# Kernel optimization log

Hardware: AMD Instinct MI355X
Metric: run time of the kernel (lower is better)

## Reference

```python
"""Two-layer interleaved hybrid trunk for a chunk-streaming encoder.

Layer i uses token mixer (i mod 2): 0 -> HGRN2 gated linear recurrence with state
expansion (chunkwise form), 1 -> FoX forgetting attention (softmax attention with a
cumulative log-forget-gate bias, swept in 128-query blocks). Each layer is
    x <- x + W_out( mixer(RMSNorm(x)) * silu(gate) )
where the layer's single combined input projection produces all mixer streams plus
the SiLU gate path (Mamba-style widened branch, no separate channel mixer).
A final RMSNorm is applied to the residual stream.

Inputs:
  x          (BATCH, SEQ, D_MODEL)
  norm_w     (DEPTH, D_MODEL)                pre-norm gains
  w_in_a     (N_A, D_MODEL, 4*D_INNER)       HGRN2 [q | f | i | gate]
  lb_logits  (N_A+1, HGRN_KEY)               forget lower-bound logits (shared across HGRN2 layers)
  o_norm_a   (N_A, D_INNER)                  HGRN2 per-head output RMSNorm gains
  w_out_a    (N_A, D_INNER, D_MODEL)
  w_in_b     (N_B, D_MODEL, 4*D_INNER+N_HEADS) FoX [q | k | v | gate | forget logits]
  b_f        (N_B, N_HEADS)                  FoX forget-gate biases
  w_out_b    (N_B, D_INNER, D_MODEL)
  final_norm (D_MODEL,)
Output: (BATCH, SEQ, D_MODEL)
"""
import math
import jax, jax.numpy as jnp
from jax import lax

D_MODEL = 4096
BATCH = 2
SEQ = 4096
DEPTH = 2

CHUNK = 64
N_MIXERS = 2
EXPAND = 2
D_INNER = EXPAND * D_MODEL
HEAD_DIM = 128
N_HEADS = D_INNER // HEAD_DIM
HGRN_EXPAND = 128
HGRN_KEY = N_HEADS * HGRN_EXPAND
HGRN_BLOCK = CHUNK // 4
Q_BLOCK = 2 * CHUNK
N_A = (DEPTH + 1) // 2
N_B = DEPTH // 2
EPS = 1e-6


def rms_norm(x, w):
    xf = x.astype(jnp.float32)
    y = xf * lax.rsqrt(jnp.mean(xf * xf, axis=-1, keepdims=True) + EPS)
    return (y * w.astype(jnp.float32)).astype(x.dtype)


def hgrn2_chunkwise(q, k, v, log_f):
    """S_t = diag(f_t) S_{t-1} + k_t outer v_t ; o_t = S_t^T q_t, computed blockwise.
    q, k, log_f: (B,S,H,DK) float32; v: (B,S,H,DV) float32 -> (B,S,H,DV)."""
    B, S, H, DK = q.shape
    DV = v.shape[-1]
    L = HGRN_BLOCK
    N = S // L

    def to_blocks(t):
        return t.reshape(B, N, L, H, t.shape[-1]).transpose(1, 0, 3, 2, 4)

    qb, kb, vb, gb = (to_blocks(t) for t in (q, k, v, log_f))
    mask = jnp.tril(jnp.ones((L, L), dtype=bool))

    def step(state, xs):
        qc, kc, vc, gc = xs
        G = jnp.cumsum(gc, axis=-2)
        q_dec = qc * jnp.exp(G)
        k_inv = kc * jnp.exp(-G)
        scores = jnp.where(mask, jnp.einsum('bhtd,bhsd->bhts', q_dec, k_inv), 0.0)
        o = (jnp.einsum('bhts,bhsv->bhtv', scores, vc)
             + jnp.einsum('bhtd,bhdv->bhtv', q_dec, state))
        G_last = G[:, :, -1:, :]
        k_end = kc * jnp.exp(G_last - G)
        state = (jnp.exp(G_last[:, :, 0, :])[..., None] * state
                 + jnp.einsum('bhsd,bhsv->bhdv', k_end, vc))
        return state, o

    state0 = jnp.zeros((B, H, DK, DV), jnp.float32)
    _, o = lax.scan(step, state0, (qb, kb, vb, gb))
    return o.transpose(1, 0, 3, 2, 4).reshape(B, S, H, DV)


def hgrn2_mixer(h, w_in, o_norm, lb):
    """h: (B,S,D) -> gated branch output (B,S,D_INNER). lb: (HGRN_KEY,) lower bound."""
    B, S, _ = h.shape
    proj = jnp.einsum('bsd,de->bse', h, w_in)
    q, f, i, gate = jnp.split(proj, 4, axis=-1)
    forget = lb + (1.0 - lb) * jax.nn.sigmoid(f.astype(jnp.float32))
    k = 1.0 - forget
    log_f = jnp.log(forget)
    qh = jax.nn.silu(q.astype(jnp.float32)).reshape(B, S, N_HEADS, HGRN_EXPAND)
    kh = k.reshape(B, S, N_HEADS, HGRN_EXPAND)
    gh = log_f.reshape(B, S, N_HEADS, HGRN_EXPAND)
    vh = i.astype(jnp.float32).reshape(B, S, N_HEADS, HEAD_DIM)
    o = hgrn2_chunkwise(qh, kh, vh, gh)
    o = o * lax.rsqrt(jnp.mean(o * o, axis=-1, keepdims=True) + EPS)
    o = o.reshape(B, S, D_INNER) * o_norm.astype(jnp.float32)
    return (o * jax.nn.silu(gate.astype(jnp.float32))).astype(h.dtype)


def fox_mixer(h, w_in, b_f):
    """Forgetting attention: logit[t,s] = q_t.k_s/sqrt(d) + c_t - c_s, s <= t,
    c = cumsum(log sigmoid(w_f.x + b_f)). h: (B,S,D) -> (B,S,D_INNER)."""
    B, S, _ = h.shape
    proj = jnp.einsum('bsd,de->bse', h, w_in)
    q, k, v, gate = jnp.split(proj[..., :4 * D_INNER], 4, axis=-1)
    f_logit = proj[..., 4 * D_INNER:].astype(jnp.float32) + b_f.astype(jnp.float32)
    c = jnp.cumsum(jax.nn.log_sigmoid(f_logit), axis=1).transpose(0, 2, 1)
    qh = q.reshape(B, S, N_HEADS, HEAD_DIM)
    kh = k.reshape(B, S, N_HEADS, HEAD_DIM)
    vh = v.reshape(B, S, N_HEADS, HEAD_DIM)
    scale = 1.0 / math.sqrt(HEAD_DIM)
    outs = []
    for start in range(0, S, Q_BLOCK):
        end = start + Q_BLOCK
        logits = jnp.einsum('bqhd,bkhd->bhqk', qh[:, start:end], kh[:, :end]).astype(jnp.float32) * scale
        logits = logits + c[:, :, start:end, None] - c[:, :, None, :end]
        q_pos = start + jnp.arange(Q_BLOCK)[:, None]
        k_pos = jnp.arange(end)[None, :]
        logits = jnp.where(q_pos >= k_pos, logits, -jnp.inf)
        p = jax.nn.softmax(logits, axis=-1)
        outs.append(jnp.einsum('bhqk,bkhd->bqhd', p.astype(vh.dtype), vh[:, :end]))
    o = jnp.concatenate(outs, axis=1).reshape(B, S, D_INNER)
    return (o.astype(jnp.float32) * jax.nn.silu(gate.astype(jnp.float32))).astype(h.dtype)


def setup_inputs(seed: int = 0) -> dict:
    key = jax.random.key(seed)
    ks = jax.random.split(key, 12)
    f32 = jnp.float32
    x = jax.random.normal(ks[0], (BATCH, SEQ, D_MODEL), f32)
    norm_w = 1.0 + 0.02 * jax.random.normal(ks[1], (DEPTH, D_MODEL), f32)
    w_in_a = jax.random.normal(ks[2], (N_A, D_MODEL, 4 * D_INNER), f32) * D_MODEL ** -0.5
    lb_logits = 0.5 * jax.random.normal(ks[3], (N_A + 1, HGRN_KEY), f32)
    o_norm_a = 1.0 + 0.02 * jax.random.normal(ks[4], (N_A, D_INNER), f32)
    w_out_a = jax.random.normal(ks[5], (N_A, D_INNER, D_MODEL), f32) * D_INNER ** -0.5
    w_in_b = jax.random.normal(ks[6], (N_B, D_MODEL, 4 * D_INNER + N_HEADS), f32) * D_MODEL ** -0.5
    b_f = jax.random.uniform(ks[7], (N_B, N_HEADS), f32, 1.0, 4.0)
    w_out_b = jax.random.normal(ks[8], (N_B, D_INNER, D_MODEL), f32) * D_INNER ** -0.5
    final_norm = 1.0 + 0.02 * jax.random.normal(ks[9], (D_MODEL,), f32)
    return {"x": x, "norm_w": norm_w, "w_in_a": w_in_a, "lb_logits": lb_logits,
            "o_norm_a": o_norm_a, "w_out_a": w_out_a, "w_in_b": w_in_b, "b_f": b_f,
            "w_out_b": w_out_b, "final_norm": final_norm}


def reference(x, norm_w, w_in_a, lb_logits, o_norm_a, w_out_a, w_in_b, b_f, w_out_b, final_norm):
    lower_bounds = jnp.cumsum(jax.nn.softmax(lb_logits.astype(jnp.float32), axis=0), axis=0)
    for i in range(DEPTH):
        h = rms_norm(x, norm_w[i])
        j = i // N_MIXERS
        if i % N_MIXERS == 0:
            y = hgrn2_mixer(h, w_in_a[j], o_norm_a[j], lower_bounds[j])
            x = x + jnp.einsum('bse,ed->bsd', y, w_out_a[j])
        else:
            y = fox_mixer(h, w_in_b[j], b_f[j])
            x = x + jnp.einsum('bse,ed->bsd', y, w_out_b[j])
    return rms_norm(x, final_norm)
```

## Files before the change

### kernel.hip

```cpp
#include <hip/hip_runtime.h>
#include <cstdio>
#include <cstdint>

constexpr int NB = 2, SEQ = 4096, D = 4096, DI = 8192, NH = 64, HD = 128;
constexpr int M = NB * SEQ;
constexpr int LDP = 4 * DI;
constexpr int NWB = 4 * DI + NH;
constexpr float EPS = 1e-6f;
namespace pg8 {
#define PG8_LAS __attribute__((address_space(3)))
typedef unsigned short bf16_t;
typedef short bf16x8 __attribute__((ext_vector_type(8)));
typedef float f32x4 __attribute__((ext_vector_type(4)));
typedef unsigned u32x4 __attribute__((ext_vector_type(4)));
constexpr int BM = 256, BK = 64, HALF = 128, HTB = HALF * BK * 2  , STAGE_BYTES = 8 * HTB, NXCD = 8, WGM = 8;

__host__ __device__ __forceinline__ int lds_byte(int r, int c) { const int st = (r >> 4) * 2 + (c >> 5), rr = r & 15, cc = c & 31, ob = rr * 64 + cc * 2; return st * 1024 + (ob ^ (((ob >> 9) & 1) << 5)); }
__host__ __device__ __forceinline__ void stage_rc(int b, int& R, int& C) { const int st = b / 1024, sb = b % 1024, swz = sb ^ (((sb >> 9) & 1) << 5); R = (st >> 1) * 16 + swz / 64; C = (st & 1) * 32 + (swz % 64) / 2; }
__host__ __device__ __forceinline__ int perm32(int rho) { const int n = rho >> 4, i = rho & 15; return 8 * (i >> 2) + 4 * n + (i & 3); }

struct Unit { int pm, pn; };
struct Gemm { const bf16_t* A; const bf16_t* Bt; int M, N, K, pad; };

struct StaticOrder {
    int nM, nN, nwg, G, c;
    __host__ __device__ void init(int M, int N, int G_, int c_) { nM = M / BM; nN = N / BM; nwg = nM * nN; G = G_; c = c_; }
    __host__ __device__ bool next(int i, Unit& u) const {
        const long L = (long)i * G + c; if (L >= nwg) return false;
        int wgid = (int)L; { const int q = nwg / NXCD, r = nwg % NXCD, xcd = wgid % NXCD, off = wgid / NXCD; wgid = (xcd < r ? xcd * (q + 1) : r * (q + 1) + (xcd - r) * q) + off; }
        const int nig = WGM * nN, gid = wgid / nig, fm = gid * WGM, gsz = (nM - fm) < WGM ? (nM - fm) : WGM;
        u.pm = fm + ((wgid % nig) % gsz); u.pn = (wgid % nig) / gsz; return true;
    }
    __device__ __forceinline__ void a_ready(const Unit&) const {}
    __device__ __forceinline__ void done(const Unit&) const {}
};

typedef float f32x2_t __attribute__((ext_vector_type(2)));
typedef __bf16 bf16x2_t __attribute__((ext_vector_type(2)));
__device__ __forceinline__ unsigned cvt_pk_bf16(float lo, float hi) { f32x2_t v = {lo, hi}; bf16x2_t b = __builtin_convertvector(v, bf16x2_t); return __builtin_bit_cast(unsigned, b); }
__device__ __forceinline__ float silu_f(float x) { return x * __builtin_amdgcn_rcpf(1.0f + __builtin_amdgcn_exp2f(-1.4426950408889634f * x)); }

template <int LAYER> struct EpiAct {
    static constexpr bool PERM = true, AFTER_DRAIN = false;
    bf16_t* O; const float* lbl; int ldc, pad;
    __device__ __forceinline__ void operator()(const f32x4 (&acc)[2][2][4][2], const Unit& u, int wr, int wc, int fr, int fq) const {
        const int sec = u.pn >> 5;
        const int row0 = u.pm * BM + wr * 64 + fr, col0 = u.pn * BM + wc * 32 + 8 * fq;
        const int mode = (LAYER == 0) ? ((sec == 0 || sec == 3) ? 1 : (sec == 1 ? 2 : 0)) : (sec == 3 ? 1 : 0);
        const int rb = row0 >> 12, rs = row0 & 4095, hh = (2 * u.pn) & 63;
        bf16_t* hm = O + ((size_t)((sec * 2 + rb) * 64 + hh) * 4096 + rs) * 128 + wc * 32 + 8 * fq;
        if (mode == 2) {
            float lb[2][8], om[2][8];
#pragma unroll
            for (int bj = 0; bj < 2; ++bj) { const int c = col0 + bj * HALF - 8192;
                const f32x4 a0 = *(const f32x4*)(lbl + c), a1 = *(const f32x4*)(lbl + c + 4), b0 = *(const f32x4*)(lbl + 8192 + c), b1 = *(const f32x4*)(lbl + 8192 + c + 4);
#pragma unroll
                for (int e = 0; e < 4; ++e) { const float x0 = __builtin_amdgcn_rcpf(1.0f + __builtin_amdgcn_exp2f(1.4426950408889634f * (b0[e] - a0[e]))), x1 = __builtin_amdgcn_rcpf(1.0f + __builtin_amdgcn_exp2f(1.4426950408889634f * (b1[e] - a1[e])));
                    lb[bj][e] = x0; om[bj][e] = 1.0f - x0; lb[bj][4 + e] = x1; om[bj][4 + e] = 1.0f - x1; } }
#pragma unroll
            for (int ai = 0; ai < 2; ++ai)
#pragma unroll
                for (int m = 0; m < 4; ++m) { bf16_t* rowp = hm + (size_t)(ai * HALF + m * 16) * 128;
#pragma unroll
                    for (int bj = 0; bj < 2; ++bj) { float v[8];
#pragma unroll
                        for (int e = 0; e < 8; ++e) { const float f = acc[ai][bj][m][e >> 2][e & 3];
                            const float sg = __builtin_amdgcn_rcpf(1.0f + __builtin_amdgcn_exp2f(-1.4426950408889634f * f));
                            v[e] = __builtin_amdgcn_logf(lb[bj][e] + om[bj][e] * sg); }
                        u32x4 w; w.x = cvt_pk_bf16(v[0], v[1]); w.y = cvt_pk_bf16(v[2], v[3]); w.z = cvt_pk_bf16(v[4], v[5]); w.w = cvt_pk_bf16(v[6], v[7]);
                        *(u32x4*)(rowp + (size_t)bj * (4096 * 128)) = w; } }
        } else if (mode == 1) {
#pragma unroll
            for (int ai = 0; ai < 2; ++ai)
#pragma unroll
                for (int m = 0; m < 4; ++m) { bf16_t* rowp = hm + (size_t)(ai * HALF + m * 16) * 128;
#pragma unroll
                    for (int bj = 0; bj < 2; ++bj) { float v[8];
#pragma unroll
                        for (int e = 0; e < 8; ++e) v[e] = silu_f(acc[ai][bj][m][e >> 2][e & 3]);
                        u32x4 w; w.x = cvt_pk_bf16(v[0], v[1]); w.y = cvt_pk_bf16(v[2], v[3]); w.z = cvt_pk_bf16(v[4], v[5]); w.w = cvt_pk_bf16(v[6], v[7]);
                        *(u32x4*)(rowp + (size_t)bj * (4096 * 128)) = w; } }
        } else {
#pragma unroll
            for (int ai = 0; ai < 2; ++ai)
#pragma unroll
                for (int m = 0; m < 4; ++m) { bf16_t* rowp = hm + (size_t)(ai * HALF + m * 16) * 128;
#pragma unroll
                    for (int bj = 0; bj < 2; ++bj) { const f32x4 v0 = acc[ai][bj][m][0], v1 = acc[ai][bj][m][1];
                        u32x4 w; w.x = cvt_pk_bf16(v0[0], v0[1]); w.y = cvt_pk_bf16(v0[2], v0[3]); w.z = cvt_pk_bf16(v1[0], v1[1]); w.w = cvt_pk_bf16(v1[2], v1[3]);
                        *(u32x4*)(rowp + (size_t)bj * (4096 * 128)) = w; } }
        }
    }
};
#ifndef EPIRES_FENCE
#define EPIRES_FENCE 0
#endif
struct EpiNull { static constexpr bool PERM = true, AFTER_DRAIN = false; int a, b;
    __device__ __forceinline__ void operator()(const f32x4 (&acc)[2][2][4][2], const Unit& u, int wr, int wc, int fr, int fq) const {
#pragma unroll
        for (int ai = 0; ai < 2; ++ai)
#pragma unroll
            for (int bj = 0; bj < 2; ++bj)
#pragma unroll
                for (int m = 0; m < 4; ++m) asm volatile("" :: "v"(acc[ai][bj][m][0]), "v"(acc[ai][bj][m][1])); } };
struct EpiRes {
    static constexpr bool PERM = false, AFTER_DRAIN = false;
    const float* base; float* out; int ldc, pad;
    __device__ __forceinline__ void operator()(const f32x4 (&acc)[2][2][4][2], const Unit& u, int wr, int wc, int fr, int fq) const {
        const int row0 = u.pm * BM + wr * 64 + fr, col0 = u.pn * BM + wc * 32 + 4 * fq;
#pragma unroll
        for (int ai = 0; ai < 2; ++ai)
#pragma unroll
            for (int m = 0; m < 4; ++m) { const size_t off = (size_t)(row0 + ai * HALF + m * 16) * ldc + col0;
#pragma unroll
                for (int bj = 0; bj < 2; ++bj)
#pragma unroll
                    for (int n = 0; n < 2; ++n) { const f32x4 bs = *(const f32x4*)(base + off + bj * HALF + n * 16); *(f32x4*)(out + off + bj * HALF + n * 16) = bs + acc[ai][bj][m][n]; }
                if (EPIRES_FENCE) asm volatile("" ::: "memory"); }
    }
};
template <class Epi, class Sched, bool ALIGN_EPI = false, bool SP2 = false>
__device__ __forceinline__ void gemm_phase(PG8_LAS unsigned char* lds, const Gemm g, const Sched& S, const Epi& E) {
    const int tid = threadIdx.x, wid = __builtin_amdgcn_readfirstlane(tid >> 6), lane = tid & 63, wr = wid >> 2, wc = wid & 3, fr = lane & 15, fq = lane >> 4;
    const int K = g.K, nt = K / BK;
    unsigned voffA[2], voffB[2];
#pragma unroll
    for (int i = 0; i < 2; ++i) { int R, C; stage_rc(tid * 16 + i * 8192, R, C); const int Rb = Epi::PERM ? ((R & ~31) + perm32(R & 31)) : R;
        voffA[i] = (unsigned)(R * K + C) * 2u; voffB[i] = (unsigned)(Rb * K + C) * 2u; }
    const size_t kstep = (size_t)(BK * 2);
    const size_t hstep = (size_t)HALF * K * 2;
    const size_t tstep = 2 * hstep;
    const unsigned ldsw = (unsigned)wid * 1024u;
    const int aoff = lds_byte(wr * 64 + fr, fq * 8), boff = lds_byte(wc * 32 + fr, fq * 8);
#define PG8_SA(b, h) (((b) * 2 + (h)) * HTB)
#define PG8_SB(b, h) ((4 + (b) * 2 + (h)) * HTB)
#define PG8_STAGE(bufoff, gbase, voff) do { _Pragma("unroll") for (int _i = 0; _i < 2; ++_i) \
        __builtin_amdgcn_global_load_lds((const unsigned*)((const char*)(gbase) + (voff)[_i]), (PG8_LAS unsigned*)(lds + (bufoff) + ldsw + _i * 8192), 16, 0, 0); } while (0)
#define PG8_LDA(dst, b, h) do { _Pragma("unroll") for (int m = 0; m < 4; ++m) _Pragma("unroll") for (int k = 0; k < 2; ++k) dst[m][k] = *(const PG8_LAS bf16x8*)(lds + PG8_SA(b, h) + aoff + m * 2048 + k * 1024); } while (0)
#define PG8_LDB(dst, b, h) do { _Pragma("unroll") for (int n = 0; n < 2; ++n) _Pragma("unroll") for (int k = 0; k < 2; ++k) dst[n][k] = *(const PG8_LAS bf16x8*)(lds + PG8_SB(b, h) + boff + n * 2048 + k * 1024); } while (0)
#define PG8_MMA(ai, bj, At, Bt) do { __builtin_amdgcn_s_setprio(1); _Pragma("unroll") for (int m = 0; m < 4; ++m) _Pragma("unroll") for (int n = 0; n < 2; ++n) _Pragma("unroll") for (int k = 0; k < 2; ++k) \
        acc[ai][bj][m][n] = __builtin_amdgcn_mfma_f32_16x16x32_bf16(Bt[n][k], At[m][k], acc[ai][bj][m][n], 0, 0, 0); __builtin_amdgcn_s_setprio(0); } while (0)
#define PG8_WAIT_V(n) asm volatile("s_waitcnt vmcnt(" #n ")" ::: "memory")
#define PG8_WAIT_L(n) asm volatile("s_waitcnt lgkmcnt(" #n ")" ::: "memory")
// ... 406 lines not shown
        p0 = __builtin_amdgcn_mfma_f32_32x32x16_bf16(b0, qr[d0], p0, 0, 0, 0);
        p1 = __builtin_amdgcn_mfma_f32_32x32x16_bf16(b1, qr[d0], p1, 0, 0, 0); }
}
template <int VB, bool SK>
__device__ __forceinline__ void pv_tile(f32x16* o, int vb0, bf16x8 pa0, bf16x8 pa1, bf16x8 pa2, bf16x8 pa3, bool act) {
    if (SK && !act) return;
#define TRRD(dst, off) asm volatile("ds_read_b64_tr_b16 %0, %1 offset:%2" : "=&v"(dst) : "v"(vb0), "i"(off) : "memory")
#define PV_D0(d0) do { s16x4 l0, l1, l2, l3, h0, h1, h2, h3; constexpr int b_ = VB * SHM_V + v_rd_off(d0, 0, 0);     \
        TRRD(l0, b_); TRRD(h0, b_ + 2048); TRRD(l1, b_ + 4096); TRRD(h1, b_ + 6144); TRRD(l2, b_ + 8192); TRRD(h2, b_ + 10240); TRRD(l3, b_ + 12288); TRRD(h3, b_ + 14336); \
        asm volatile("s_waitcnt lgkmcnt(0)" ::: "memory"); SBAR();                 \
        o[d0] = __builtin_amdgcn_mfma_f32_32x32x16_bf16(pa0, (bf16x8){l0[0], l0[1], l0[2], l0[3], h0[0], h0[1], h0[2], h0[3]}, o[d0], 0, 0, 0);   \
        o[d0] = __builtin_amdgcn_mfma_f32_32x32x16_bf16(pa1, (bf16x8){l1[0], l1[1], l1[2], l1[3], h1[0], h1[1], h1[2], h1[3]}, o[d0], 0, 0, 0);   \
        o[d0] = __builtin_amdgcn_mfma_f32_32x32x16_bf16(pa2, (bf16x8){l2[0], l2[1], l2[2], l2[3], h2[0], h2[1], h2[2], h2[3]}, o[d0], 0, 0, 0);   \
        o[d0] = __builtin_amdgcn_mfma_f32_32x32x16_bf16(pa3, (bf16x8){l3[0], l3[1], l3[2], l3[3], h3[0], h3[1], h3[2], h3[3]}, o[d0], 0, 0, 0); } while (0)
    PV_D0(0); PV_D0(1); PV_D0(2); PV_D0(3);
#undef PV_D0
#undef TRRD
}

template <class TIn, class TOut> struct BlockRef { const TIn* Q; const TIn* K; const TIn* V; const TIn* G; TOut* O; int P0; };
template <class TIn> struct Seam {
    bf16x8 qr[8];
    bf16x8 st_v0, st_v1, st_k0, st_k1; f32x4 sf0, sf1, sf2, sf3;
    f32x4 tq[16];
};
__device__ __forceinline__ int swa_jlo(int P0, int W) { const int lowk = P0 - W + 1; return lowk > 0 ? lowk / KVBLK : 0; }
__device__ __forceinline__ int swa_jhi(int P0, int skv) { int j = (P0 + QB - 1) / KVBLK + 1; return j > skv / KVBLK ? skv / KVBLK : j; }
#define ROW(p, k0, rr) ((p) + (size_t)((k0) + (rr)) * LDQ + sc)
#define VMW() asm volatile("s_waitcnt vmcnt(0)" ::: "memory")
#define VMWN(n) asm volatile("s_waitcnt vmcnt(%0)" :: "i"(n) : "memory")
#define SLOAD_H(Kp, Vp, k0) do { const char* kb__ = (const char*)((Kp) + (size_t)(k0) * LDQ); const char* vb__ = (const char*)((Vp) + (size_t)(k0) * LDQ);     \
                         S.st_v0 = *(const bf16x8*)(vb__ + svoff); S.st_v1 = *(const bf16x8*)(vb__ + (size_t)32 * LDQ * 2 + svoff);              \
                         S.st_k0 = *(const bf16x8*)(kb__ + svoff); S.st_k1 = *(const bf16x8*)(kb__ + (size_t)32 * LDQ * 2 + svoff); } while (0)
#define SWRITE_HK(bf) do { *(bf16x8*)(K_lds + (bf) * SHM_K + kws) = S.st_k0; *(bf16x8*)(K_lds + (bf) * SHM_K + kws + 32 * 256) = S.st_k1; } while (0)
#define SWRITE_HV(bf) do { *(bf16x8*)(V_lds + (bf) * SHM_V + vst0) = S.st_v0; *(bf16x8*)(V_lds + (bf) * SHM_V + vst1) = S.st_v1; } while (0)
#define SWRITE_H(bf) do { SWRITE_HV(bf); SWRITE_HK(bf); } while (0)
#define SLOAD_F(p, k0) do { S.sf0 = *(const f32x4*)ROW(p, k0, sr); S.sf1 = *(const f32x4*)(ROW(p, k0, sr) + 4);                \
                            S.sf2 = *(const f32x4*)ROW(p, k0, 32 + sr); S.sf3 = *(const f32x4*)(ROW(p, k0, 32 + sr) + 4); } while (0)
#define SWRITE_KF(bf) do { *(bf16x8*)(K_lds + (bf) * SHM_K + kws) = pack8(S.sf0, S.sf1); *(bf16x8*)(K_lds + (bf) * SHM_K + kws + 32 * 256) = pack8(S.sf2, S.sf3); } while (0)
#define SWRITE_VF(bf) do { *(bf16x8*)(V_lds + (bf) * SHM_V + vst0) = pack8(S.sf0, S.sf1); *(bf16x8*)(V_lds + (bf) * SHM_V + vst1) = pack8(S.sf2, S.sf3); } while (0)
template <class TIn, class TOut>
__device__ __forceinline__ void causal_swa_prime(const BlockRef<TIn, TOut>& cur, int skv, int W, char* lds, Seam<TIn>& S) {
    constexpr bool F32 = same_t<TIn, float>::v;
    const int tid = threadIdx.x, wid = __builtin_amdgcn_readfirstlane(tid >> 6), lane = tid & 63, r32 = lane & 31, hi = lane >> 5;
    const int sr = tid >> 4, sc = (tid & 15) * 8, kws = KSWZ(sr, sc * 2); char* K_lds = lds + 2 * SHM_V;
    const unsigned svoff = (unsigned)(sr * LDQ + sc) * 2u, qvoff = (unsigned)(r32 * LDQ + hi * 8) * 2u;
    const int kb0 = (swa_jhi(cur.P0, skv) - 1) * KVBLK; (void)W;
    for (int d0 = 0; d0 < 8; ++d0) S.qr[d0] = *(const bf16x8*)((const char*)(cur.Q + (size_t)(wid * QBLK) * LDQ) + d0 * 32 + qvoff);
    if constexpr (F32) { SLOAD_F((const float*)cur.K, kb0); VMW(); SWRITE_KF(0); SBAR(); SLOAD_F((const float*)cur.V, kb0); }
    else { SLOAD_H(cur.K, cur.V, kb0); VMW(); SWRITE_HK(0); }
    __syncthreads();
}
template <class TIn, class TOut>
__device__ __forceinline__ void causal_swa_block(const BlockRef<TIn, TOut>& cur, const BlockRef<TIn, TOut>& nxt, int skv, int W, char* lds, Seam<TIn>& S) {
    constexpr bool F32 = same_t<TIn, float>::v;
    const int tid = threadIdx.x, wid = __builtin_amdgcn_readfirstlane(tid >> 6), lane = tid & 63, r32 = lane & 31, hi = lane >> 5;
    const int j_lo = swa_jlo(cur.P0, W);
    int j_hi = (cur.P0 + QB - 1) / KVBLK + 1; if (j_hi > skv / KVBLK) j_hi = skv / KVBLK;
    const int NT = j_hi - j_lo;
    const int kbn = (swa_jhi(nxt.P0, skv) - 1) * KVBLK;
    const int qlo = cur.P0 + wid * QBLK, qm = qlo + r32 - 4 * hi;
    char* V_lds = lds; char* K_lds = lds + 2 * SHM_V;
    const float* cl = (const float*)(lds + C_OFF);
    float* ws = (float*)(lds + 2 * SHM_V + 2 * SHM_K) + wid * 64; float* li_l = ws, * al_l = ws + 32;
    float m_reg = -1e30f, l_reg = 0; f32x16 o[4] = {};
    const int sr = tid >> 4, sc = (tid & 15) * 8, vst0 = v_st(sr, sc), vst1 = v_st(32 + sr, sc), kws = KSWZ(sr, sc * 2);
    const unsigned svoff = (unsigned)(sr * LDQ + sc) * 2u, qvoff = (unsigned)(r32 * LDQ + hi * 8) * 2u;
    const int vb0 = (int)(uintptr_t)V_lds + v_rd_base(lane);
    const TIn* Kh = cur.K; const TIn* Vh = cur.V;
#define RESC(a) do { if (__any((a) < 1.f)) { if (hi == 0) al_l[r32] = (a); asm volatile("s_waitcnt lgkmcnt(0)" ::: "memory");              \
                     for (int d_ = 0; d_ < 4; ++d_) for (int r = 0; r < 16; ++r) o[d_][r] *= al_l[crow(r, hi)]; } } while (0)
#define KBASE(t) ((j_hi - 1 - (t)) * KVBLK)
#define ACT(t) (KBASE(t) <= qlo + QBLK - 1 && KBASE(t) + KVBLK - 1 >= qlo - W + 1)
#define MASKT(P0_, P1_, t) do { const int kb_ = KBASE(t); bias_tile(P0_, P1_, cl, kb_, hi); if ((!SK || ACT(t)) && (kb_ + KVBLK - 1 > qlo || kb_ <= qlo + QBLK - 1 - W)) mask_tile(P0_, P1_, qm - kb_, (unsigned)W); } while (0)
    constexpr int NQL = F32 ? 16 : 8;
    constexpr bool SK = WSKIP && !F32;
#define SEAM_K0() do { VMWN(NQL); if constexpr (F32) { SWRITE_KF(0); SBAR(); SLOAD_F((const float*)nxt.V, kbn); } else { SWRITE_HK(0); } SBAR(); } while (0)
    f32x16 pA0, pA1, pB0, pB1; float mnA, mnB, alA, alB; bf16x8 pa0, pa1, pa2, pa3;
    if constexpr (F32) { VMW(); SWRITE_VF(0); SBAR(); } else { SWRITE_HV(0); SBAR(); }
    if (NT > 1) { if constexpr (F32) SLOAD_F((const float*)Kh, KBASE(1)); else SLOAD_H(Kh, Vh, KBASE(1)); }
    SBAR(); qkt<0, SK>(pA0, pA1, K_lds, r32, hi, S.qr, ACT(0));
    if constexpr (F32) { if (NT > 1) { VMW(); SWRITE_KF(1); SBAR(); SLOAD_F((const float*)Vh, KBASE(1)); } }
    MASKT(pA0, pA1, 0); partialSM(pA0, pA1, m_reg, mnA, alA);
    if (NT > 1) { VMW(); if constexpr (F32) { SWRITE_VF(1); SBAR(); if (NT > 2) SLOAD_F((const float*)Kh, KBASE(2)); } else SWRITE_H(1); }
    __syncthreads();
#define HALF_STEP(PX0, PX1, mnX, alX, PY0, PY1, alY, t, KB, VB, SB) do {                                                      \
        SBAR(); qkt<KB, SK>(PX0, PX1, K_lds, r32, hi, S.qr, ACT(t));                                             \
        finishSM(PY0, PY1, alY, l_reg, pa0, pa1, pa2, pa3); SBAR();                                                           \
        if ((t) + 1 < NT) { if constexpr (F32) { VMW(); SWRITE_KF(SB); SBAR(); SLOAD_F((const float*)Vh, KBASE((t) + 1)); }  \
                            else { SLOAD_H(Kh, Vh, KBASE((t) + 1)); } SBAR(); }                                               \
        pv_tile<VB, SK>(o, vb0, pa0, pa1, pa2, pa3, ACT((t) - 1)); MASKT(PX0, PX1, (t)); partialSM(PX0, PX1, m_reg, mnX, alX);                                        \
        __syncthreads();                                                                                                      \
        if ((t) + 1 < NT) { VMW(); if constexpr (F32) { SWRITE_VF(SB); SBAR(); if ((t) + 2 < NT) SLOAD_F((const float*)Kh, KBASE((t) + 2)); } \
                            else { SWRITE_H(SB); } }                                                                          \
        RESC(alX); __syncthreads(); } while (0)
    for (int t = 1; t + 1 < NT; t += 2) {
        HALF_STEP(pB0, pB1, mnB, alB, pA0, pA1, alA, t, 1, 0, 0);
        HALF_STEP(pA0, pA1, mnA, alA, pB0, pB1, alB, t + 1, 0, 1, 1);
    }
    const bool even = (NT & 1) == 0;
    if (even) { SBAR(); qkt<1, SK>(pB0, pB1, K_lds, r32, hi, S.qr, ACT(NT - 1)); SBAR(); }
#define QROW(e) (nxt.Q + (size_t)(wid * QBLK + r32) * LDQ + ((e) >> 1) * 16 + hi * 8 + ((e) & 1) * 4)
    if constexpr (F32) { SLOAD_F((const float*)nxt.K, kbn); SBAR();
#pragma unroll
        for (int e = 0; e < 8; ++e) S.tq[e] = *(const f32x4*)QROW(e); }
    else { SLOAD_H(nxt.K, nxt.V, kbn); SBAR();
#pragma unroll
        for (int d0 = 0; d0 < 8; ++d0) S.qr[d0] = *(const bf16x8*)((const char*)(nxt.Q + (size_t)(wid * QBLK) * LDQ) + d0 * 32 + qvoff); }
    SBAR();
    finishSM(pA0, pA1, alA, l_reg, pa0, pa1, pa2, pa3); SBAR();
    if constexpr (F32) {
#pragma unroll
        for (int e = 8; e < 16; ++e) S.tq[e] = *(const f32x4*)QROW(e); SBAR(); }
#undef QROW
    pv_tile<0, SK>(o, vb0, pa0, pa1, pa2, pa3, ACT(even ? NT - 2 : NT - 1));
    if (even) { MASKT(pB0, pB1, NT - 1); partialSM(pB0, pB1, m_reg, mnB, alB); __syncthreads(); RESC(alB);
// ... 39 lines not shown
#undef VMWN
#undef SLOAD_H
#undef SWRITE_HK
#undef SWRITE_HV
#undef SWRITE_H
#undef SLOAD_F
#undef SWRITE_KF
#undef SWRITE_VF

__host__ __device__ inline int swa_nramp(int nqb, int W, int qoff) { const int t = W - 1 - qoff; const int n = t < 0 ? 0 : t / QB + 1; return n > nqb ? nqb : n; }
__host__ __device__ inline int swa_nx(int nqb, int nramp, int order) { return (order & ORDER_PAIRED) ? (nramp + 1) / 2 + (nqb - nramp) : nqb; }
struct SwaItem { int bh, qb0, qb1; };
__device__ __forceinline__ SwaItem swa_decode(int L, int nb, int nh, int nhkv, int nqb, int nx, int nramp, int order) {
    const int G = nh / nhkv; SwaItem it; int x;
    if ((order & ORDER_XCD) && (nb * nhkv) % 8 == 0) { const int xcd = L & 7, k = L >> 3, per = G * nx, gi = k / per, r = k - gi * per;
        it.bh = (gi * 8 + xcd) * G + r / nx; x = r % nx; }
    else { it.bh = L / nx; x = L - it.bh * nx; }
    if (order & ORDER_PAIRED) { const int ns = nqb - nramp;
        if (x < ns) { it.qb0 = it.qb1 = nqb - 1 - x; } else { it.qb0 = x - ns; it.qb1 = nramp - 1 - it.qb0; } }
    else { it.qb0 = it.qb1 = ((order & 3) == ORDER_REVERSED) ? nqb - 1 - x : x; }
    return it;
}
template <class TIn, class TOut>
__device__ __forceinline__ BlockRef<TIn, TOut> swa_ref(const SwaItem& it, int pass, const TIn* Q, const TIn* K, const TIn* V, TOut* O,
                                                    int nh, int nhkv, int sq, int skv, int qoff) {
    const int qb = pass ? it.qb1 : it.qb0, kvh = it.bh / (nh / nhkv);
    BlockRef<TIn, TOut> r;
    const int b_ = it.bh / nh, h_ = it.bh % nh; (void)kvh; (void)K; (void)V;
    const TIn* rowb = Q + (size_t)(b_ * nh + h_) * sq * LDQ;
    r.Q = rowb + (size_t)qb * QB * LDQ; r.K = rowb + SECSZ; r.V = rowb + 2 * SECSZ; r.G = r.Q + 3 * SECSZ;
    r.O = O + ((size_t)b_ * sq + (size_t)qb * QB) * LDO + h_ * D; r.P0 = qoff + qb * QB;
    return r;
}

constexpr int WT_OFF = STG_OFF + NW * QBLK * STG_ROW, ATT_LDS = WT_OFF + 64;
__device__ __forceinline__ void load_c(char* lds, const float* LS, int bh) {
    int tid = threadIdx.x; asm volatile("" : "+v"(tid));
    const int lane = tid & 63, wv = tid >> 6;
    const f32x4* src = (const f32x4*)(LS + (size_t)bh * SEQ) + 2 * tid;
    const f32x4 a = src[0], b = src[1];
    float v[8]; v[0] = a[0]; v[1] = v[0] + a[1]; v[2] = v[1] + a[2]; v[3] = v[2] + a[3]; v[4] = v[3] + b[0]; v[5] = v[4] + b[1]; v[6] = v[5] + b[2]; v[7] = v[6] + b[3];
    float inc = v[7];
#pragma unroll
    for (int o = 1; o < 64; o <<= 1) { const float t = __uint_as_float(__builtin_amdgcn_ds_bpermute(((lane - o) & 63) << 2, __float_as_uint(inc))); if (lane >= o) inc += t; }
    float* wt = (float*)(lds + WT_OFF);
    if (lane == 63) wt[wv] = inc;
    __syncthreads();
    float base = inc - v[7];
#pragma unroll
    for (int w = 0; w < 7; ++w) if (w < wv) base += wt[w];
    f32x4* dst = (f32x4*)(lds + C_OFF) + 2 * tid;
    dst[0] = (f32x4){base + v[0], base + v[1], base + v[2], base + v[3]}; dst[1] = (f32x4){base + v[4], base + v[5], base + v[6], base + v[7]};
}
__device__ __forceinline__ void attn_phase(char* lds, const bf16* P, const float* LS, bf16* Y, int blk, int nblk) {
    constexpr int nqb = SQ / QB, nramp = nqb, nx = (nramp + 1) / 2, total = nx * B * H;
    int L = blk; if (L >= total) return;
    SwaItem it = swa_decode(L, B, H, HKV, nqb, nx, nramp, ORDER); int pass = 0;
    BlockRef<bf16, bf16> cur = swa_ref<bf16, bf16>(it, 0, P, P, P, Y, H, HKV, SQ, SKV, QOFF);
    Seam<bf16> S;
    load_c(lds, LS, it.bh);
    causal_swa_prime<bf16, bf16>(cur, SKV, WINDOW, lds, S);
    for (;;) {
        const bool more_pass = pass == 0 && it.qb1 != it.qb0, more_item = L + nblk < total, last = !more_pass && !more_item;
        SwaItem itn = it; int passn = pass + 1, Ln = L;
        if (!more_pass) { passn = 0; Ln = more_item ? L + nblk : L; itn = swa_decode(Ln, B, H, HKV, nqb, nx, nramp, ORDER); }
        const BlockRef<bf16, bf16> nxt = last ? cur : swa_ref<bf16, bf16>(itn, passn, P, P, P, Y, H, HKV, SQ, SKV, QOFF);
        causal_swa_block<bf16, bf16>(cur, nxt, SKV, WINDOW, lds, S);
        if (last) break;
        if (itn.bh != it.bh) { load_c(lds, LS, itn.bh); __syncthreads(); }
        cur = nxt; it = itn; pass = passn; L = Ln;
    }
}
}

__device__ __forceinline__ void flogit_phase(const bf16* __restrict__ HB, const bf16* __restrict__ WF, const float* __restrict__ b_f, float* __restrict__ LS, int blk, int nblk) {
    typedef short bf16x8_t __attribute__((ext_vector_type(8)));
    const int tid = threadIdx.x, wid = __builtin_amdgcn_readfirstlane(tid >> 6), lane = tid & 63, n = lane & 15, g = lane >> 4;
    for (int rb = blk; rb < M / 32; rb += nblk) {
        const int r0 = rb * 32 + (wid >> 2) * 16, h0 = (wid & 3) * 16;
        const bf16x8_t* ap = (const bf16x8_t*)(HB + (size_t)(r0 + n) * D + 8 * g);
        const bf16x8_t* bp = (const bf16x8_t*)(WF + (size_t)(h0 + n) * D + 8 * g);
        f32x4 acc = (f32x4){0.f, 0.f, 0.f, 0.f};
#pragma unroll 8
        for (int k = 0; k < D / 32; ++k) acc = __builtin_amdgcn_mfma_f32_16x16x32_bf16(ap[4 * k], bp[4 * k], acc, 0, 0, 0);
        const float bias = b_f[h0 + n];
        f32x4 o;
#pragma unroll
        for (int j = 0; j < 4; ++j) { const float z = acc[j] + bias; const float e = __builtin_amdgcn_exp2f(-1.4426950408889634f * fabsf(z));
            o[j] = fminf(z, 0.f) - 0.6931471805599453f * __builtin_amdgcn_logf(1.0f + e); }
        const int row = r0 + 4 * g, b = row / SEQ, s = row % SEQ;
        *(f32x4*)(LS + ((size_t)b * NH + h0 + n) * SEQ + s) = o;
    }
}

#define XB_TMO      128
#define XB_XCNT(j)  (256  + 64 * (j))
#define XB_XSUB(j)  (1280 + 64 * (j))
#define XB_XGEN(j)  (2304 + 64 * (j))
#define XB_TOP      3328
#define XB_TOPGEN   3392
#define XCD_BAR_WORDS 3456
#define XB_SPIN_CAP (1u << 18)

__device__ __forceinline__ unsigned xb_ld(unsigned* p)              { return __hip_atomic_load(p, __ATOMIC_RELAXED, __HIP_MEMORY_SCOPE_AGENT); }
__device__ __forceinline__ unsigned xb_add(unsigned* p, unsigned v) { return __hip_atomic_fetch_add(p, v, __ATOMIC_RELAXED, __HIP_MEMORY_SCOPE_AGENT); }
__device__ __forceinline__ unsigned xb_xcc_id() { return (unsigned)__builtin_amdgcn_s_getreg((3 << 11) | 20) & 0xFu; }
#define XB_SPIN(cond, bar) do { unsigned _sp = 0; while (cond) { __builtin_amdgcn_s_sleep(1); \
    if ((++_sp & 255u) == 0u) { if (xb_ld(&(bar)[XB_TMO])) break; if (_sp > XB_SPIN_CAP) { atomicAdd(&(bar)[XB_TMO], 1u); break; } } } } while (0)

struct XcdBarrier {
    unsigned* bar; unsigned x;
    volatile LAS unsigned* st;
};

__device__ __forceinline__ XcdBarrier xcd_barrier_post(unsigned* bar, volatile LAS unsigned* st) {
    XcdBarrier b; b.bar = bar; b.x = xb_xcc_id(); b.st = st;
    if (threadIdx.x == 0) (void)xb_add(&bar[XB_XCNT(b.x)], 1u);
    return b;
}
__device__ __forceinline__ void xcd_barrier_complete(unsigned* bar, unsigned x, unsigned& nloc, unsigned& nx) {
    const unsigned G = gridDim.x * gridDim.y * gridDim.z;
    unsigned sum, cnt, mine, sp = 0u;
    for (;;) {
        sum = 0u; cnt = 0u; mine = 0u;
#pragma unroll
        for (unsigned j = 0; j < 16; ++j) { const unsigned c = xb_ld(&bar[XB_XCNT(j)]); sum += c; cnt += (c > 0u) ? 1u : 0u; mine = (j == x) ? c : mine; }
        if (sum == G) break;
        __builtin_amdgcn_s_sleep(1);
        if ((++sp & 255u) == 0u) { if (xb_ld(&bar[XB_TMO])) break; if (sp > XB_SPIN_CAP) { atomicAdd(&bar[XB_TMO], 1u); break; } }
    }
    nloc = mine > 0u ? mine : 1u; nx = cnt > 0u ? cnt : 1u;
}

__device__ __forceinline__ void xcd_barrier(const XcdBarrier& b) {
    asm volatile("s_waitcnt vmcnt(0)" ::: "memory");
    __syncthreads();
    if (threadIdx.x == 0) {
        unsigned* bar = b.bar;
        __builtin_amdgcn_s_waitcnt(0);
        unsigned nloc = b.st[0], nx = b.st[1];
        if (nloc == 0u) { xcd_barrier_complete(bar, b.x, nloc, nx); b.st[0] = nloc; b.st[1] = nx; }
        const unsigned old = xb_add(&bar[XB_XSUB(b.x)], 1u);
        const unsigned gen = old / nloc;
        if (old + 1u == (gen + 1u) * nloc) {
            __builtin_amdgcn_fence(__ATOMIC_RELEASE, "agent");
            asm volatile("s_waitcnt vmcnt(0)" ::: "memory");
            const unsigned og = xb_add(&bar[XB_TOP], 1u);
            const unsigned tg = og / nx;
            if (og + 1u == (tg + 1u) * nx) xb_add(&bar[XB_TOPGEN], 1u);
            else XB_SPIN(xb_ld(&bar[XB_TOPGEN]) == tg, bar);
            __builtin_amdgcn_fence(__ATOMIC_ACQUIRE, "agent");
            xb_add(&bar[XB_XGEN(b.x)], 1u);
            asm volatile("s_waitcnt vmcnt(0)" ::: "memory");
        } else {
            XB_SPIN(xb_ld(&bar[XB_XGEN(b.x)]) == gen, bar);
            __builtin_amdgcn_fence(__ATOMIC_ACQUIRE, "agent");
            asm volatile("s_waitcnt vmcnt(0)" ::: "memory");
        }
    }
    __syncthreads();
}

constexpr int CW_BAR = 1024;
constexpr size_t CTL_ZERO_BYTES = 32768;
constexpr int LDS_TOTAL = 163840;
constexpr int MISC_OFF = LDS_TOTAL - 64;
static_assert(fox::ATT_LDS <= MISC_OFF && scan::LDS_BYTES <= MISC_OFF && pg8::STAGE_BYTES <= MISC_OFF && 8 * 8448 <= MISC_OFF, "LDS map");
#ifndef MK_N_LAUNCHES
#define MK_N_LAUNCHES 1
#endif
constexpr int N_PHASES = 9;
struct Args { const float* in[10]; float* out; unsigned char* ws; int ph_lo, ph_hi; };
__global__ void __launch_bounds__(512, 2) mega_fwd(Args args) {
    extern __shared__ __attribute__((aligned(16))) unsigned char lds[];
    LAS unsigned char* L = (LAS unsigned char*)lds;
    volatile LAS unsigned* MISC = (volatile LAS unsigned*)(L + MISC_OFF);
    const int tid = threadIdx.x, lane = tid & 63, wave = __builtin_amdgcn_readfirstlane(tid >> 6);
    const int G = gridDim.x, bx = blockIdx.x;
    if (tid < 16) MISC[tid] = 0u;
    __syncthreads();
    unsigned char* ws = args.ws;
    XcdBarrier bar; bar.bar = (unsigned*)(ws + WS_CTL) + CW_BAR; bar.x = 0; bar.st = nullptr;
    if (MK_N_LAUNCHES != N_PHASES) bar = xcd_barrier_post((unsigned*)(ws + WS_CTL) + CW_BAR, MISC + 8);
    const float* x = args.in[0]; const float* norm_w = args.in[1]; const float* w_in_a = args.in[2]; const float* lb_logits = args.in[3]; const float* o_norm_a = args.in[4];
    const float* w_out_a = args.in[5]; const float* w_in_b = args.in[6]; const float* b_f = args.in[7]; const float* w_out_b = args.in[8]; const float* final_norm = args.in[9];
    float* out = args.out;
    bf16* WA = (bf16*)(ws + WS_WA); bf16* WB = (bf16*)(ws + WS_WB); bf16* WF = (bf16*)(ws + WS_WF); bf16* WOA = (bf16*)(ws + WS_WOA); bf16* WOB = (bf16*)(ws + WS_WOB);
    bf16* HB = (bf16*)(ws + WS_HB); float* X1 = (float*)(ws + WS_X1); bf16* P = (bf16*)(ws + WS_P); bf16* Y = (bf16*)(ws + WS_Y); float* LS = (float*)(ws + WS_LS);
    const int lo = args.ph_lo, hi = args.ph_hi;
#define IN(k) (lo <= (k) && (k) < hi)
#define SEAM(k) do { if (IN(k) && IN((k) + 1)) xcd_barrier(bar); } while (0)
#ifndef REPEAT_PHASE
#define REPEAT_PHASE (-1)
#endif
#define RUN(k, ...) do { if (IN(k)) { __VA_ARGS__ if (REPEAT_PHASE == (k)) { xcd_barrier(bar); __VA_ARGS__ } } } while (0)
#ifdef PROBE_NULL_GEMM1
#define PROBE_EXTRA() do { xcd_barrier(bar); pg8::Gemm g{HB, WA, M, LDP, D, 0}; pg8::StaticOrder S; S.init(M, LDP, G, bx); pg8::EpiNull E{0, 0}; pg8::gemm_phase<pg8::EpiNull, pg8::StaticOrder, true, true>(L, g, S, E); } while (0)
#else
#define PROBE_EXTRA() do { } while (0)
#endif

    RUN(0, { prologue_phase(L, 0, x, norm_w, w_in_a, w_out_a, w_in_b, w_out_b, ws, bx, G, wave, lane); } );
    SEAM(0);
    RUN(1, { pg8::Gemm g{HB, WA, M, LDP, D, 0}; pg8::StaticOrder S; S.init(M, LDP, G, bx); pg8::EpiAct<0> E{P, lb_logits, LDP, 0};
        pg8::gemm_phase<pg8::EpiAct<0>, pg8::StaticOrder, true, true>(L, g, S, E); } );
    if (IN(1)) PROBE_EXTRA();
    SEAM(1);
    RUN(2, { if (G >= 2 * NB * NH) { if (bx < NB * NH) scan::scan_unit(L, P, o_norm_a, Y, bx); else prologue_phase(L, 1, x, norm_w, w_in_a, w_out_a, w_in_b, w_out_b, ws, bx - NB * NH, G - NB * NH, wave, lane); }
              else { for (int bh = bx; bh < NB * NH; bh += G) scan::scan_unit(L, P, o_norm_a, Y, bh); prologue_phase(L, 1, x, norm_w, w_in_a, w_out_a, w_in_b, w_out_b, ws, bx, G, wave, lane); } } );
    SEAM(2);
    RUN(3, { pg8::Gemm g{Y, WOA, M, D, DI, 0}; pg8::StaticOrder S; S.init(M, D, G, bx); pg8::EpiRes E{x, X1, D, 0};
        pg8::gemm_phase<pg8::EpiRes, pg8::StaticOrder, true, true>(L, g, S, E); } );
    SEAM(3);
    RUN(4, { const int gw = bx * 8 + wave, NGW = G * 8; for (int m = gw; m < M; m += NGW) rms_row_bf16(X1 + (size_t)m * D, norm_w + D, HB + (size_t)m * D, lane); } );
    SEAM(4);
    RUN(5, { flogit_phase(HB, WF, b_f, LS, bx, G);
        pg8::Gemm g{HB, WB, M, LDP, D, 0}; pg8::StaticOrder S; S.init(M, LDP, G, bx); pg8::EpiAct<1> E{P, nullptr, LDP, 0};
        pg8::gemm_phase<pg8::EpiAct<1>, pg8::StaticOrder, true, true>(L, g, S, E); } );
    SEAM(5);
    RUN(6, { fox::attn_phase((char*)lds, P, LS, Y, bx, G); } );
    SEAM(6);
    RUN(7, { pg8::Gemm g{Y, WOB, M, D, DI, 0}; pg8::StaticOrder S; S.init(M, D, G, bx); pg8::EpiRes E{X1, out, D, 0};
        pg8::gemm_phase<pg8::EpiRes, pg8::StaticOrder, true, true>(L, g, S, E); } );
    SEAM(7);
    RUN(8, { const int gw = bx * 8 + wave, NGW = G * 8; for (int m = gw; m < M; m += NGW) rms_row_f32(out + (size_t)m * D, final_norm, out + (size_t)m * D, lane); } );
#undef IN
#undef SEAM
}

extern "C" void kernel_launch(void* const* d_in, const int* in_sizes, int n_in, void* d_out, int out_size, void* d_ws, size_t ws_size, hipStream_t stream) {
    static int grid = 0;
    if (grid == 0) {
        if (n_in != 10 || in_sizes[0] != M * D || out_size != M * D || ws_size < WS_END) { fprintf(stderr, "kernel_launch: unexpected shapes (n_in %d, in0 %d, out %d, ws %zu < %zu); nothing launched\n", n_in, n_in > 0 ? in_sizes[0] : -1, out_size, ws_size, (size_t)WS_END); grid = -1; return; }
        int dev = 0, cus = 0, per_cu = 0;
        if (hipGetDevice(&dev) != hipSuccess || hipDeviceGetAttribute(&cus, hipDeviceAttributeMultiprocessorCount, dev) != hipSuccess) { fprintf(stderr, "kernel_launch: device query failed\n"); grid = -1; return; }
        if (hipFuncSetAttribute((const void*)mega_fwd, hipFuncAttributeMaxDynamicSharedMemorySize, LDS_TOTAL) != hipSuccess) { fprintf(stderr, "kernel_launch: hipFuncSetAttribute(%d B LDS) failed\n", LDS_TOTAL); grid = -1; return; }
        if (hipOccupancyMaxActiveBlocksPerMultiprocessor(&per_cu, (const void*)mega_fwd, 512, LDS_TOTAL) != hipSuccess || per_cu < 1)
            fprintf(stderr, "kernel_launch: note: occupancy query reports %d workgroups per CU\n", per_cu);
        (void)hipGetLastError();
        grid = cus;
    }
    if (grid < 0) return;
    if (hipMemsetAsync((char*)d_ws + WS_CTL, 0, CTL_ZERO_BYTES, stream) != hipSuccess) { fprintf(stderr, "kernel_launch: hipMemsetAsync failed\n"); return; }
    Args a{};
    for (int i = 0; i < 10; ++i) a.in[i] = (const float*)d_in[i];
    a.out = (float*)d_out; a.ws = (unsigned char*)d_ws;
#if MK_N_LAUNCHES == 1
    a.ph_lo = 0; a.ph_hi = N_PHASES;
    hipLaunchKernelGGL(mega_fwd, dim3(grid), dim3(512), LDS_TOTAL, stream, a);
#else
    for (int p = 0; p < N_PHASES; ++p) { a.ph_lo = p; a.ph_hi = p + 1; hipLaunchKernelGGL(mega_fwd, dim3(grid), dim3(512), LDS_TOTAL, stream, a); }
#endif
    const hipError_t le = hipPeekAtLastError();
    if (le != hipSuccess) fprintf(stderr, "kernel_launch: launch failed: %s\n", hipGetErrorName(le));
}
```

Measured before the change: 5.947 ms.

## Skip negligible FoX key blocks via norm-bounded decay threshold and dynamic queue

The FoX projection epilogue now records per-head maximum squared q/k row norms via atomicMax. The attention phase uses them to derive a threshold. Key blocks whose cumulative forget-gate decay already exceeds that bound are dropped from the start of each query block's sweep. Query blocks are also handed out through a global atomic work counter, heaviest-first, instead of a static paired ramp schedule. This is meant to cut attention work on far-past keys whose softmax weight is provably negligible. The costs are extra reductions and atomics in the GEMM epilogue, and a bound-based skip that may drift slightly from exact results.

```diff
diff --git a/kernel.hip b/kernel.hip
--- a/kernel.hip
+++ b/kernel.hip
@@ -42,7 +42,7 @@
 
 template <int LAYER> struct EpiAct {
     static constexpr bool PERM = true, AFTER_DRAIN = false;
-    bf16_t* O; const float* lbl; int ldc, pad;
+    bf16_t* O; const float* lbl; unsigned* nrm; int ldc, pad;
     __device__ __forceinline__ void operator()(const f32x4 (&acc)[2][2][4][2], const Unit& u, int wr, int wc, int fr, int fq) const {
         const int sec = u.pn >> 5;
         const int row0 = u.pm * BM + wr * 64 + fr, col0 = u.pn * BM + wc * 32 + 8 * fq;
@@ -81,6 +81,7 @@
                         u32x4 w; w.x = cvt_pk_bf16(v[0], v[1]); w.y = cvt_pk_bf16(v[2], v[3]); w.z = cvt_pk_bf16(v[4], v[5]); w.w = cvt_pk_bf16(v[6], v[7]);
                         *(u32x4*)(rowp + (size_t)bj * (4096 * 128)) = w; } }
         } else {
+            float nmax[2] = {0.f, 0.f};
 #pragma unroll
             for (int ai = 0; ai < 2; ++ai)
 #pragma unroll
@@ -88,7 +89,16 @@
 #pragma unroll
                     for (int bj = 0; bj < 2; ++bj) { const f32x4 v0 = acc[ai][bj][m][0], v1 = acc[ai][bj][m][1];
                         u32x4 w; w.x = cvt_pk_bf16(v0[0], v0[1]); w.y = cvt_pk_bf16(v0[2], v0[3]); w.z = cvt_pk_bf16(v1[0], v1[1]); w.w = cvt_pk_bf16(v1[2], v1[3]);
-                        *(u32x4*)(rowp + (size_t)bj * (4096 * 128)) = w; } }
+                        *(u32x4*)(rowp + (size_t)bj * (4096 * 128)) = w;
+                        if (LAYER == 1 && sec < 2) { float ss = (v0[0] * v0[0] + v0[1] * v0[1]) + (v0[2] * v0[2] + v0[3] * v0[3]) + (v1[0] * v1[0] + v1[1] * v1[1]) + (v1[2] * v1[2] + v1[3] * v1[3]);
+                            ss += __shfl_xor(ss, 16); ss += __shfl_xor(ss, 32); nmax[bj] = fmaxf(nmax[bj], ss); } } }
+            if (LAYER == 1 && sec < 2) {
+#pragma unroll
+                for (int bj = 0; bj < 2; ++bj) { float v = nmax[bj];
+#pragma unroll
+                    for (int o = 1; o < 16; o <<= 1) v = fmaxf(v, __shfl_xor(v, o));
+                    if (fr == 0 && fq == 0) atomicMax(nrm + ((size_t)(sec * 128 + rb * 64 + hh + bj)) * 4 + wc, __float_as_uint(v)); }
+            }
         }
     }
 };
@@ -601,16 +611,17 @@
     __syncthreads();
 }
 template <class TIn, class TOut>
-__device__ __forceinline__ void causal_swa_block(const BlockRef<TIn, TOut>& cur, const BlockRef<TIn, TOut>& nxt, int skv, int W, char* lds, Seam<TIn>& S) {
+__device__ __forceinline__ void causal_swa_block(const BlockRef<TIn, TOut>& cur, const BlockRef<TIn, TOut>& nxt, int skv, int W, char* lds, Seam<TIn>& S, float thr) {
     constexpr bool F32 = same_t<TIn, float>::v;
     const int tid = threadIdx.x, wid = __builtin_amdgcn_readfirstlane(tid >> 6), lane = tid & 63, r32 = lane & 31, hi = lane >> 5;
-    const int j_lo = swa_jlo(cur.P0, W);
     int j_hi = (cur.P0 + QB - 1) / KVBLK + 1; if (j_hi > skv / KVBLK) j_hi = skv / KVBLK;
-    const int NT = j_hi - j_lo;
     const int kbn = (swa_jhi(nxt.P0, skv) - 1) * KVBLK;
     const int qlo = cur.P0 + wid * QBLK, qm = qlo + r32 - 4 * hi;
     char* V_lds = lds; char* K_lds = lds + 2 * SHM_V;
     const float* cl = (const float*)(lds + C_OFF);
+    int j_lo; { const int lastk = 64 * lane + 63; const bool skip = (lastk < cur.P0) && (cl[cur.P0] - cl[lastk] < -thr);
+        const unsigned long long keep = __ballot(!skip); j_lo = keep ? (int)__builtin_ctzll(keep) : 0; (void)W; }
+    const int NT = j_hi - j_lo;
     float* ws = (float*)(lds + 2 * SHM_V + 2 * SHM_K) + wid * 64; float* li_l = ws, * al_l = ws + 32;
     float m_reg = -1e30f, l_reg = 0; f32x16 o[4] = {};
     const int sr = tid >> 4, sc = (tid & 15) * 8, vst0 = v_st(sr, sc), vst1 = v_st(32 + sr, sc), kws = KSWZ(sr, sc * 2);
@@ -756,23 +767,41 @@
     f32x4* dst = (f32x4*)(lds + C_OFF) + 2 * tid;
     dst[0] = (f32x4){base + v[0], base + v[1], base + v[2], base + v[3]}; dst[1] = (f32x4){base + v[4], base + v[5], base + v[6], base + v[7]};
 }
-__device__ __forceinline__ void attn_phase(char* lds, const bf16* P, const float* LS, bf16* Y, int blk, int nblk) {
-    constexpr int nqb = SQ / QB, nramp = nqb, nx = (nramp + 1) / 2, total = nx * B * H;
-    int L = blk; if (L >= total) return;
-    SwaItem it = swa_decode(L, B, H, HKV, nqb, nx, nramp, ORDER); int pass = 0;
-    BlockRef<bf16, bf16> cur = swa_ref<bf16, bf16>(it, 0, P, P, P, Y, H, HKV, SQ, SKV, QOFF);
+__device__ __forceinline__ BlockRef<bf16, bf16> blk_ref(int id, const bf16* P, bf16* Y, int& bh) {
+    constexpr int nqb = SQ / QB; bh = id % (B * H); const int qb = nqb - 1 - id / (B * H);
+    SwaItem it; it.bh = bh; it.qb0 = it.qb1 = qb;
+    return swa_ref<bf16, bf16>(it, 0, P, P, P, Y, H, HKV, SQ, SKV, QOFF);
+}
+__device__ __forceinline__ float skip_thr(const float* NRM, int bh) {
+    const float* nq = NRM + (size_t)bh * 4; const float* nk = NRM + (size_t)(B * H + bh) * 4;
+    const float q2 = (nq[0] + nq[1]) + (nq[2] + nq[3]), k2 = (nk[0] + nk[1]) + (nk[2] + nk[3]);
+    return 118.0f + 2.04f * SCALE * sqrtf(q2 * k2);
+}
+__device__ __forceinline__ void attn_phase(char* lds, const bf16* P, const float* LS, const float* NRM, bf16* Y, unsigned* qctr, int blk, int nblk) {
+    constexpr int total = B * H * (SQ / QB);
+    volatile int* qslot = (volatile int*)(lds + WT_OFF + 32);
+    (void)blk; (void)nblk;
+    if (threadIdx.x == 0) { qslot[0] = (int)atomicAdd(qctr, 1u); qslot[1] = (int)atomicAdd(qctr, 1u); }
+    __syncthreads();
+    int id0 = __builtin_amdgcn_readfirstlane(qslot[0]), id1 = __builtin_amdgcn_readfirstlane(qslot[1]);
+    if (id0 >= total) return;
+    int bh0, bh1 = 0;
+    BlockRef<bf16, bf16> cur = blk_ref(id0, P, Y, bh0);
     Seam<bf16> S;
-    load_c(lds, LS, it.bh);
+    load_c(lds, LS, bh0);
     causal_swa_prime<bf16, bf16>(cur, SKV, WINDOW, lds, S);
     for (;;) {
-        const bool more_pass = pass == 0 && it.qb1 != it.qb0, more_item = L + nblk < total, last = !more_pass && !more_item;
-        SwaItem itn = it; int passn = pass + 1, Ln = L;
-        if (!more_pass) { passn = 0; Ln = more_item ? L + nblk : L; itn = swa_decode(Ln, B, H, HKV, nqb, nx, nramp, ORDER); }
-        const BlockRef<bf16, bf16> nxt = last ? cur : swa_ref<bf16, bf16>(itn, passn, P, P, P, Y, H, HKV, SQ, SKV, QOFF);
-        causal_swa_block<bf16, bf16>(cur, nxt, SKV, WINDOW, lds, S);
+        const bool last = id1 >= total;
+        const BlockRef<bf16, bf16> nxt = last ? cur : blk_ref(id1, P, Y, bh1);
+        int id2 = total;
+        if (threadIdx.x == 0 && !last) id2 = (int)atomicAdd(qctr, 1u);
+        const float thr = skip_thr(NRM, bh0);
+        causal_swa_block<bf16, bf16>(cur, nxt, SKV, WINDOW, lds, S, thr);
         if (last) break;
-        if (itn.bh != it.bh) { load_c(lds, LS, itn.bh); __syncthreads(); }
-        cur = nxt; it = itn; pass = passn; L = Ln;
+        if (threadIdx.x == 0) qslot[0] = id2;
+        load_c(lds, LS, bh1); __syncthreads();
+        id1 = __builtin_amdgcn_readfirstlane(qslot[0]);
+        cur = nxt; bh0 = bh1;
     }
 }
 }
@@ -867,6 +896,8 @@
 
 constexpr int CW_BAR = 1024;
 constexpr size_t CTL_ZERO_BYTES = 32768;
+constexpr size_t QCTR_OFF = 28672;
+constexpr size_t NRM_OFF = 24576;
 constexpr int LDS_TOTAL = 163840;
 constexpr int MISC_OFF = LDS_TOTAL - 64;
 static_assert(fox::ATT_LDS <= MISC_OFF && scan::LDS_BYTES <= MISC_OFF && pg8::STAGE_BYTES <= MISC_OFF && 8 * 8448 <= MISC_OFF, "LDS map");
@@ -906,7 +937,7 @@
 
     RUN(0, { prologue_phase(L, 0, x, norm_w, w_in_a, w_out_a, w_in_b, w_out_b, ws, bx, G, wave, lane); } );
     SEAM(0);
-    RUN(1, { pg8::Gemm g{HB, WA, M, LDP, D, 0}; pg8::StaticOrder S; S.init(M, LDP, G, bx); pg8::EpiAct<0> E{P, lb_logits, LDP, 0};
+    RUN(1, { pg8::Gemm g{HB, WA, M, LDP, D, 0}; pg8::StaticOrder S; S.init(M, LDP, G, bx); pg8::EpiAct<0> E{P, lb_logits, nullptr, LDP, 0};
         pg8::gemm_phase<pg8::EpiAct<0>, pg8::StaticOrder, true, true>(L, g, S, E); } );
     if (IN(1)) PROBE_EXTRA();
     SEAM(1);
@@ -919,10 +950,10 @@
     RUN(4, { const int gw = bx * 8 + wave, NGW = G * 8; for (int m = gw; m < M; m += NGW) rms_row_bf16(X1 + (size_t)m * D, norm_w + D, HB + (size_t)m * D, lane); } );
     SEAM(4);
     RUN(5, { flogit_phase(HB, WF, b_f, LS, bx, G);
-        pg8::Gemm g{HB, WB, M, LDP, D, 0}; pg8::StaticOrder S; S.init(M, LDP, G, bx); pg8::EpiAct<1> E{P, nullptr, LDP, 0};
+        pg8::Gemm g{HB, WB, M, LDP, D, 0}; pg8::StaticOrder S; S.init(M, LDP, G, bx); pg8::EpiAct<1> E{P, nullptr, (unsigned*)(ws + WS_CTL + NRM_OFF), LDP, 0};
         pg8::gemm_phase<pg8::EpiAct<1>, pg8::StaticOrder, true, true>(L, g, S, E); } );
     SEAM(5);
-    RUN(6, { fox::attn_phase((char*)lds, P, LS, Y, bx, G); } );
+    RUN(6, { fox::attn_phase((char*)lds, P, LS, (const float*)(ws + WS_CTL + NRM_OFF), Y, (unsigned*)(ws + WS_CTL + QCTR_OFF), bx, G); } );
     SEAM(6);
     RUN(7, { pg8::Gemm g{Y, WOB, M, D, DI, 0}; pg8::StaticOrder S; S.init(M, D, G, bx); pg8::EpiRes E{X1, out, D, 0};
         pg8::gemm_phase<pg8::EpiRes, pg8::StaticOrder, true, true>(L, g, S, E); } );
```

Result: faster. 5.809 ms (-2.3%).
